# Performance work log

Hardware: AMD Instinct MI355X
Metric: run time of the kernel (lower is better)

The kernel has to match this reference:

```python
"""Two layers of a chunk-causal hybrid streaming encoder (parallel head groups:
Conformer convolution module || DSA indexer-selected sparse attention), followed
in each layer by a SwiGLU FFN, with DeepNorm post-normalisation.

Two request groups share all weights:
  (i)  x_prompt (BATCH, SEQ, D_MODEL): first SEQ frames of new streams, positions 0..SEQ-1.
  (ii) x_sample (DEC_BATCH, DEC_SEQ, D_MODEL): next DEC_SEQ frames of running streams,
       positions PAST_LEN..PAST_LEN+DEC_SEQ-1, with caches
       cache_k, cache_v   (DEPTH, DEC_BATCH, PAST_LEN, N_KV_HEADS, HEAD_DIM)  rotary-applied K, V
       cache_k_idx        (DEPTH, DEC_BATCH, PAST_LEN, IDX_DIM)               rotary-applied indexer keys
       state_conv         (DEPTH, DEC_BATCH, CONV_WIDTH-1, C_CONV)            last GLU-output rows

Returns the tuple
  (y_prompt      (BATCH, SEQ, D_MODEL),
   y_sample      (DEC_BATCH, DEC_SEQ, D_MODEL),
   new_k_p       (DEPTH, BATCH, SEQ, N_KV_HEADS, HEAD_DIM),
   new_v_p       (DEPTH, BATCH, SEQ, N_KV_HEADS, HEAD_DIM),
   new_kidx_p    (DEPTH, BATCH, SEQ, IDX_DIM),
   new_conv_p    (DEPTH, BATCH, CONV_WIDTH-1, C_CONV),
   new_k_s       (DEPTH, DEC_BATCH, DEC_SEQ, N_KV_HEADS, HEAD_DIM),
   new_v_s       (DEPTH, DEC_BATCH, DEC_SEQ, N_KV_HEADS, HEAD_DIM),
   new_kidx_s    (DEPTH, DEC_BATCH, DEC_SEQ, IDX_DIM),
   new_conv_s    (DEPTH, DEC_BATCH, CONV_WIDTH-1, C_CONV))
"""
import jax, jax.numpy as jnp
from jax import lax

D_MODEL = 1024
BATCH = 4
SEQ = 4096
DEPTH = 2
DEC_BATCH = 16
DEC_SEQ = 64
PAST_LEN = 4096

CHUNK = 64
C_CONV = D_MODEL // 2
CONV_WIDTH = 31
HEAD_DIM = 64
N_HEADS = (D_MODEL // 2) // HEAD_DIM
N_KV_HEADS = 2
GROUP = N_HEADS // N_KV_HEADS
ATTN_WIDTH = N_HEADS * HEAD_DIM
MIX_WIDTH = C_CONV + ATTN_WIDTH
N_IDX_HEADS = 8
IDX_DIM = 64
TOPK_MAX = 256
ROPE_THETA = 10000.0
QUERY_BLOCK = 128
D_FF = -(-8 * D_MODEL // (3 * 256)) * 256
IN_DIM = 2 * C_CONV + (N_HEADS + 2 * N_KV_HEADS) * HEAD_DIM + N_IDX_HEADS * IDX_DIM + IDX_DIM + N_IDX_HEADS
ALPHA = (2 * DEPTH) ** 0.25
BETA = (8 * DEPTH) ** -0.25
ATTN_SCALE = HEAD_DIM ** -0.5
IDX_SCALE = IDX_DIM ** -0.5
IDX_HEAD_SCALE = N_IDX_HEADS ** -0.5
LN_EPS = 1e-5


def layer_norm(x, g, b):
    xf = x.astype(jnp.float32)
    mu = jnp.mean(xf, axis=-1, keepdims=True)
    var = jnp.mean(jnp.square(xf - mu), axis=-1, keepdims=True)
    y = (xf - mu) * lax.rsqrt(var + LN_EPS) * g.astype(jnp.float32) + b.astype(jnp.float32)
    return y.astype(x.dtype)


def rope(x, pos):
    half = x.shape[-1] // 2
    inv = ROPE_THETA ** (-jnp.arange(half, dtype=jnp.float32) / half)
    ang = pos.astype(jnp.float32)[:, None] * inv[None, :]
    cos = jnp.cos(ang)[None, :, None, :]
    sin = jnp.sin(ang)[None, :, None, :]
    xf = x.astype(jnp.float32)
    x1, x2 = xf[..., :half], xf[..., half:]
    return jnp.concatenate([x1 * cos - x2 * sin, x2 * cos + x1 * sin], axis=-1).astype(x.dtype)


def conv_mixer(u, conv_state, conv_w, conv_b, ln_g, ln_b):
    full = jnp.concatenate([conv_state.astype(u.dtype), u], axis=1)
    y = lax.conv_general_dilated(full, conv_w[:, None, :].astype(u.dtype), window_strides=(1,),
                                 padding='VALID', dimension_numbers=('NWC', 'WIO', 'NWC'),
                                 feature_group_count=C_CONV) + conv_b
    y = jax.nn.silu(layer_norm(y, ln_g, ln_b))
    return y, full[:, -(CONV_WIDTH - 1):]


def dsa_attention(q, k, v, qi, ki, wi, q_pos, topk):
    B, T = q.shape[0], q.shape[1]
    S = k.shape[1]
    qb = min(QUERY_BLOCK, T)
    nb = T // qb
    key_chunk = jnp.arange(S, dtype=jnp.int32) // CHUNK
    ki32 = ki.astype(jnp.float32)
    bidx = jnp.arange(B)[:, None, None]

    def block(args):
        q_b, qi_b, wi_b, pos_b = args
        q_chunk = pos_b // CHUNK
        admit = key_chunk[None, :] <= q_chunk[:, None]
        dots = jnp.einsum('bqhd,bsd->bqhs', qi_b.astype(jnp.float32), ki32) * IDX_SCALE
        score = jnp.einsum('bqh,bqhs->bqs', wi_b.astype(jnp.float32), jax.nn.relu(dots))
        score = jnp.where(admit[None], score, -jnp.inf)
        _, idx = lax.top_k(score, topk)
        valid = (idx // CHUNK) <= q_chunk[None, :, None]
        kg = k[bidx, idx].astype(jnp.float32)
        vg = v[bidx, idx].astype(jnp.float32)
        qg = q_b.reshape(B, qb, N_KV_HEADS, GROUP, HEAD_DIM).astype(jnp.float32)
        logits = jnp.einsum('bqgrd,bqkgd->bqgrk', qg, kg) * ATTN_SCALE
        logits = jnp.where(valid[:, :, None, None, :], logits, -jnp.inf)
        p = jax.nn.softmax(logits, axis=-1)
        o = jnp.einsum('bqgrk,bqkgd->bqgrd', p, vg)
        return o.reshape(B, qb, ATTN_WIDTH).astype(q.dtype)

    def split(a):
        return jnp.moveaxis(a.reshape((B, nb, qb) + a.shape[2:]), 1, 0)

    out = lax.map(block, (split(q), split(qi), split(wi), q_pos.reshape(nb, qb)))
    return jnp.moveaxis(out, 0, 1).reshape(B, T, ATTN_WIDTH)


def trunk_layer(x, conv_state, k_past, v_past, ki_past,
                w_in, conv_w, conv_b, cln_g, cln_b, w_o, ln1_g, ln1_b,
                w_gate_up, w_down, ln2_g, ln2_b):
    B, T, _ = x.shape
    past = k_past.shape[1]
    pos = jnp.arange(T, dtype=jnp.int32) + past
    sizes = (C_CONV, C_CONV, ATTN_WIDTH, N_KV_HEADS * HEAD_DIM, N_KV_HEADS * HEAD_DIM,
             N_IDX_HEADS * IDX_DIM, IDX_DIM, N_IDX_HEADS)
    points = [sum(sizes[:i + 1]) for i in range(len(sizes) - 1)]
    h = x @ w_in
    a, g, q, k, v, qi, ki, wi = jnp.split(h, points, axis=-1)
    u = a * jax.nn.sigmoid(g)
    conv_out, new_conv = conv_mixer(u, conv_state, conv_w, conv_b, cln_g, cln_b)
    q = rope(q.reshape(B, T, N_HEADS, HEAD_DIM), pos)
    k = rope(k.reshape(B, T, N_KV_HEADS, HEAD_DIM), pos)
    v = v.reshape(B, T, N_KV_HEADS, HEAD_DIM)
    qi = rope(qi.reshape(B, T, N_IDX_HEADS, IDX_DIM), pos)
    ki = rope(ki[:, :, None, :], pos)[:, :, 0]
    wi = wi * IDX_HEAD_SCALE
    k_all = jnp.concatenate([k_past.astype(k.dtype), k], axis=1)
    v_all = jnp.concatenate([v_past.astype(v.dtype), v], axis=1)
    ki_all = jnp.concatenate([ki_past.astype(ki.dtype), ki], axis=1)
    topk = min(TOPK_MAX, k_all.shape[1] // 4)
    attn_out = dsa_attention(q, k_all, v_all, qi, ki_all, wi, pos, topk)
    mix = jnp.concatenate([conv_out, attn_out], axis=-1) @ w_o
    x = layer_norm(ALPHA * x + mix, ln1_g, ln1_b)
    gate, up = jnp.split(x @ w_gate_up, 2, axis=-1)
    ffn = (jax.nn.silu(gate) * up) @ w_down
    x = layer_norm(ALPHA * x + ffn, ln2_g, ln2_b)
    return x, k, v, ki, new_conv


def setup_inputs(seed: int = 0) -> dict:
    key = jax.random.key(seed)
    ks = jax.random.split(key, 20)

    def nrm(k, shape, s):
        return jax.random.normal(k, shape, jnp.float32) * s

    return {
        "x_prompt": nrm(ks[0], (BATCH, SEQ, D_MODEL), 1.0),
        "x_sample": nrm(ks[1], (DEC_BATCH, DEC_SEQ, D_MODEL), 1.0),
        "cache_k": nrm(ks[2], (DEPTH, DEC_BATCH, PAST_LEN, N_KV_HEADS, HEAD_DIM), 1.0),
        "cache_v": nrm(ks[3], (DEPTH, DEC_BATCH, PAST_LEN, N_KV_HEADS, HEAD_DIM), 1.0),
        "cache_k_idx": nrm(ks[4], (DEPTH, DEC_BATCH, PAST_LEN, IDX_DIM), 1.0),
        "state_conv": nrm(ks[5], (DEPTH, DEC_BATCH, CONV_WIDTH - 1, C_CONV), 0.5),
        "w_in": nrm(ks[6], (DEPTH, D_MODEL, IN_DIM), D_MODEL ** -0.5),
        "conv_w": nrm(ks[7], (DEPTH, CONV_WIDTH, C_CONV), CONV_WIDTH ** -0.5),
        "conv_b": nrm(ks[8], (DEPTH, C_CONV), 0.02),
        "conv_ln_g": 1.0 + nrm(ks[9], (DEPTH, C_CONV), 0.02),
        "conv_ln_b": nrm(ks[10], (DEPTH, C_CONV), 0.02),
        "w_o": nrm(ks[11], (DEPTH, MIX_WIDTH, D_MODEL), MIX_WIDTH ** -0.5 * BETA),
        "ln1_g": 1.0 + nrm(ks[12], (DEPTH, D_MODEL), 0.02),
        "ln1_b": nrm(ks[13], (DEPTH, D_MODEL), 0.02),
        "w_gate_up": nrm(ks[14], (DEPTH, D_MODEL, 2 * D_FF), D_MODEL ** -0.5),
        "w_down": nrm(ks[15], (DEPTH, D_FF, D_MODEL), D_FF ** -0.5 * BETA),
        "ln2_g": 1.0 + nrm(ks[16], (DEPTH, D_MODEL), 0.02),
        "ln2_b": nrm(ks[17], (DEPTH, D_MODEL), 0.02),
    }


def reference(x_prompt, x_sample, cache_k, cache_v, cache_k_idx, state_conv,
              w_in, conv_w, conv_b, conv_ln_g, conv_ln_b, w_o, ln1_g, ln1_b,
              w_gate_up, w_down, ln2_g, ln2_b):
    Bp = x_prompt.shape[0]
    dt = x_prompt.dtype
    empty_kv = jnp.zeros((Bp, 0, N_KV_HEADS, HEAD_DIM), dt)
    empty_ki = jnp.zeros((Bp, 0, IDX_DIM), dt)
    zero_conv = jnp.zeros((Bp, CONV_WIDTH - 1, C_CONV), dt)
    hp, hs = x_prompt, x_sample
    kp, vp, kip, cp = [], [], [], []
    ksl, vsl, kisl, csl = [], [], [], []
    for l in range(DEPTH):
        w = (w_in[l], conv_w[l], conv_b[l], conv_ln_g[l], conv_ln_b[l], w_o[l],
             ln1_g[l], ln1_b[l], w_gate_up[l], w_down[l], ln2_g[l], ln2_b[l])
        hp, k1, v1, ki1, c1 = trunk_layer(hp, zero_conv, empty_kv, empty_kv, empty_ki, *w)
        hs, k2, v2, ki2, c2 = trunk_layer(hs, state_conv[l], cache_k[l], cache_v[l], cache_k_idx[l], *w)
        kp.append(k1); vp.append(v1); kip.append(ki1); cp.append(c1)
        ksl.append(k2); vsl.append(v2); kisl.append(ki2); csl.append(c2)
    return (hp, hs,
            jnp.stack(kp), jnp.stack(vp), jnp.stack(kip), jnp.stack(cp),
            jnp.stack(ksl), jnp.stack(vsl), jnp.stack(kisl), jnp.stack(csl))
```

## Files before the change

kernel.hip:

```cpp
#include <hip/hip_runtime.h>
#include <hip/hip_cooperative_groups.h>
#include <cstdio>
#include <cstdint>
namespace cg = cooperative_groups;

#ifndef DUP_PART
#define DUP_PART 0
#endif
#ifndef MK_COOP
#define MK_COOP 1
#endif

typedef unsigned short bf16_t;
typedef short bf16x8 __attribute__((ext_vector_type(8)));
typedef float f32x4 __attribute__((ext_vector_type(4)));
typedef float f32x16 __attribute__((ext_vector_type(16)));
typedef unsigned u32x4 __attribute__((ext_vector_type(4)));

constexpr int DM = 1024, TP = 16384, TSM = 1024, TT = TP + TSM;
constexpr int NIN = 2376, NINP = 2560, DFF = 2816, NGU = 5632;
constexpr int NTHR = 512, NQ = 8;
constexpr int SP = 4096, SS = 4160;
constexpr int LDS_BYTES = NQ * SS * 4 + NQ * 256 * 2;
constexpr float ALPHA = 1.4142135623730951f;
// ... 369 lines not shown
                        uint2 w; w.x = pk_bf16(o1[n][0], o1[n][1]); w.y = pk_bf16(o1[n][2], o1[n][3]);
                        *(uint2*)(kb + d) = w;
                        w.x = pk_bf16(o2[n][0], o2[n][1]); w.y = pk_bf16(o2[n][2], o2[n][3]);
                        *(uint2*)(kb + d + 32) = w;
                    }
                }
            }
        }
    }
};

struct EpiWo {
    static constexpr bool PERM = false, AFTER_DRAIN = false;
    int l;
    __device__ __forceinline__ void operator()(const AccT& acc, const pg8::Unit& u, int wr, int wc, int fr, int fq) const {
        KP& p = kparams();
#pragma unroll
        for (int ai = 0; ai < 2; ++ai)
#pragma unroll
        for (int m = 0; m < 4; ++m) {
            const int row = u.pm * 256 + ai * 128 + wr * 64 + m * 16 + fr;
            const float* xr = (l == 0) ? ((row < TP) ? p.x_prompt + (size_t)row * DM : p.x_sample + (size_t)(row - TP) * DM) : p.F + (size_t)row * DM;
            float* fo = p.F + (size_t)row * DM;
#pragma unroll
            for (int bj = 0; bj < 2; ++bj)
#pragma unroll
            for (int n = 0; n < 2; ++n) {
                const int c = u.pn * 256 + bj * 128 + wc * 32 + n * 16 + fq * 4;
                const float4 x = *(const float4*)(xr + c);
                const pg8::f32x4 a = acc[ai][bj][m][n];
                *(float4*)(fo + c) = make_float4(ALPHA * x.x + a[0], ALPHA * x.y + a[1], ALPHA * x.z + a[2], ALPHA * x.w + a[3]);
            }
        }
    }
};
struct EpiGu {
    static constexpr bool PERM = false, AFTER_DRAIN = false;
    int pad_;
    __device__ __forceinline__ void operator()(const AccT& acc, const pg8::Unit& u, int wr, int wc, int fr, int fq) const {
        KP& p = kparams();
#pragma unroll
        for (int ai = 0; ai < 2; ++ai)
#pragma unroll
        for (int m = 0; m < 4; ++m) {
            const int row = u.pm * 256 + ai * 128 + wr * 64 + m * 16 + fr;
#pragma unroll
            for (int n = 0; n < 2; ++n) {
                float a[4];
#pragma unroll
                for (int j = 0; j < 4; ++j) { const float g = acc[ai][0][m][n][j]; a[j] = g * sigmoidf_(g) * acc[ai][1][m][n][j]; }
                uint2 w; w.x = pk_bf16(a[0], a[1]); w.y = pk_bf16(a[2], a[3]);
                *(uint2*)(p.act + (size_t)row * DFF + 128 * u.pn + 32 * wc + n * 16 + fq * 4) = w;
            }
        }
    }
};
struct EpiDn {
    static constexpr bool PERM = false, AFTER_DRAIN = false;
    int pad_;
    __device__ __forceinline__ void operator()(const AccT& acc, const pg8::Unit& u, int wr, int wc, int fr, int fq) const {
        KP& p = kparams();
#pragma unroll
        for (int ai = 0; ai < 2; ++ai)
#pragma unroll
        for (int m = 0; m < 4; ++m) {
            float* fo = p.F + (size_t)(u.pm * 256 + ai * 128 + wr * 64 + m * 16 + fr) * DM;
#pragma unroll
            for (int bj = 0; bj < 2; ++bj)
#pragma unroll
            for (int n = 0; n < 2; ++n) {
                const int c = u.pn * 256 + bj * 128 + wc * 32 + n * 16 + fq * 4;
                const float4 x = *(const float4*)(fo + c);
                const pg8::f32x4 a = acc[ai][bj][m][n];
                *(float4*)(fo + c) = make_float4(ALPHA * x.x + a[0], ALPHA * x.y + a[1], ALPHA * x.z + a[2], ALPHA * x.w + a[3]);
            }
        }
    }
};
template <class Epi>
__device__ __forceinline__ void gemm_run(const bf16_t* A, const bf16_t* Bt, int M, int N, int K, unsigned char* lds, const Epi& e) {
    pg8::Gemm g; g.A = A; g.Bt = Bt; g.M = M; g.N = N; g.K = K; g.Kl = K;
    pg8::StaticOrder S; S.init(M, N, (int)gridDim.x, (int)blockIdx.x);
    pg8::gemm_phase<Epi, pg8::StaticOrder, true, true>((PG8_LAS unsigned char*)lds, g, S, e);
}
struct OneUnit {
    int has; pg8::Unit u;
    __device__ __forceinline__ bool next(int i, pg8::Unit& o) const { if (i != 0 || !has) return false; o = u; return true; }
    __device__ __forceinline__ void a_ready(const pg8::Unit&) const {}
    __device__ __forceinline__ void done(const pg8::Unit&) const {}
};
struct EpiPart {
    static constexpr bool PERM = false, AFTER_DRAIN = false;
    float* dst;
    __device__ __forceinline__ void operator()(const AccT& acc, const pg8::Unit& u, int wr, int wc, int fr, int fq) const {
#pragma unroll
        for (int ai = 0; ai < 2; ++ai)
#pragma unroll
        for (int m = 0; m < 4; ++m) {
            float* fo = dst + (size_t)(u.pm * 256 + ai * 128 + wr * 64 + m * 16 + fr) * DM;
#pragma unroll
            for (int bj = 0; bj < 2; ++bj)
#pragma unroll
            for (int n = 0; n < 2; ++n) {
                const pg8::f32x4 a = acc[ai][bj][m][n];
                *(float4*)(fo + u.pn * 256 + bj * 128 + wc * 32 + n * 16 + fq * 4) = make_float4(a[0], a[1], a[2], a[3]);
            }
        }
    }
};
__device__ __forceinline__ void gemm_tail(KP& p, const bf16_t* A, const bf16_t* Bt, int K, int nsplit, unsigned char* lds) {
    const int c = blockIdx.x, nitems = 16 * nsplit;
    const int item = c < nitems ? c : 0, tile = item / nsplit, sl = item - tile * nsplit;
    int k0, kl;
    if (K == DM) { k0 = 256 * sl; kl = 256; } else { k0 = 384 * sl; kl = (sl == nsplit - 1) ? 512 : 384; }
    pg8::Gemm g; g.A = A + (size_t)TP * K + k0; g.Bt = Bt + k0; g.M = TSM; g.N = DM; g.K = K; g.Kl = kl;
    OneUnit S; S.has = c < nitems; S.u.pm = tile >> 2; S.u.pn = tile & 3;
    EpiPart e; e.dst = p.part + (size_t)sl * TSM * DM;
    pg8::gemm_phase<EpiPart, OneUnit, false, true>((PG8_LAS unsigned char*)lds, g, S, e);
}

__device__ __forceinline__ void ln_phase(KP& p, int l, int which) {
    const int tid = opaque_tid(), lane = tid & 63, wid = tid >> 6;
    const float* g = (which == 1 ? p.ln1_g : p.ln2_g) + l * DM;
    const float* bb = (which == 1 ? p.ln1_b : p.ln2_b) + l * DM;
    const bool fin = (which == 2 && l == 1);
    for (int row = blockIdx.x * 8 + wid; row < TT; row += gridDim.x * 8) {
        float* fr = p.F + (size_t)row * DM;
        float4 v[4];
        float s = 0.f;
#pragma unroll
        for (int i = 0; i < 4; ++i) v[i] = *(const float4*)(fr + i * 256 + lane * 4);
        if (row >= TP) {
            const int nsp = (which == 1) ? 4 : 7;
            const float* pr = p.part + (size_t)(row - TP) * DM;
#pragma unroll
            for (int i = 0; i < 4; ++i) {
                float4 x = v[i];
                if (which == 1 && l == 0) x = *(const float4*)(p.x_sample + (size_t)(row - TP) * DM + i * 256 + lane * 4);
                float4 a = make_float4(ALPHA * x.x, ALPHA * x.y, ALPHA * x.z, ALPHA * x.w);
                for (int sp = 0; sp < nsp; ++sp) { const float4 q = *(const float4*)(pr + (size_t)sp * TSM * DM + i * 256 + lane * 4); a.x += q.x; a.y += q.y; a.z += q.z; a.w += q.w; }
                v[i] = a;
            }
        }
#pragma unroll
        for (int i = 0; i < 4; ++i) s += (v[i].x + v[i].y) + (v[i].z + v[i].w);
#pragma unroll
        for (int o = 32; o >= 1; o >>= 1) s += __shfl_xor(s, o);
        const float mean = s * (1.0f / 1024.0f);
        float q = 0.f;
#pragma unroll
        for (int i = 0; i < 4; ++i) { const float a = v[i].x - mean, b = v[i].y - mean, c = v[i].z - mean, d = v[i].w - mean; q += (a * a + b * b) + (c * c + d * d); }
#pragma unroll
        for (int o = 32; o >= 1; o >>= 1) q += __shfl_xor(q, o);
        const float rstd = rsqrtf(q * (1.0f / 1024.0f) + LN_EPS);
#pragma unroll
        for (int i = 0; i < 4; ++i) {
            const int c = i * 256 + lane * 4;
            const float4 gg = *(const float4*)(g + c), be = *(const float4*)(bb + c);
            const float4 o = make_float4((v[i].x - mean) * rstd * gg.x + be.x, (v[i].y - mean) * rstd * gg.y + be.y, (v[i].z - mean) * rstd * gg.z + be.z, (v[i].w - mean) * rstd * gg.w + be.w);
            if (fin) *(float4*)(p.out + (size_t)row * DM + c) = o;
            else {
                *(float4*)(fr + c) = o;
                uint2 w; w.x = pk_bf16(o.x, o.y); w.y = pk_bf16(o.z, o.w);
                *(uint2*)(p.ab + (size_t)row * DM + c) = w;
            }
        }
    }
}

__device__ __forceinline__ void conv_unit(KP& p, int l, int cu, unsigned char* lds) {
    const int tid5 = opaque_tid(), hb = tid5 >> 8, tid = tid5 & 255, lane = tid & 63, wid = tid >> 6;
    const int row0 = cu * 16;
    bool isS; int b, t0, pos; tok_decode(row0, isS, b, t0, pos);
    const int seq_row0 = row0 - t0, tb = t0 + 8 * hb;
    unsigned* xs = (unsigned*)(lds + hb * 40960);
    float* red = (float*)(lds + 81920 + hb * 512);
    const unsigned* ug = (const unsigned*)p.u;
    for (int rep = 0; rep < (DUP_PART == 5 ? 2 : 1); ++rep) {
    __syncthreads();
    {
        const int nneg = tb < 30 ? 30 - tb : 0;
#pragma unroll
        for (int i = 0; i < 38; ++i) {
            const int tok = tb - 30 + i;
            const int tokc = tok < 0 ? 0 : tok;
            unsigned v = ug[(size_t)(seq_row0 + tokc) * 256 + tid];
            if (i < 30 && i < nneg) {
                v = 0u;
                if (isS) { const float2 s = *(const float2*)(p.state_conv + ((size_t)(l * 16 + b) * 30 + (30 + tok)) * 512 + 2 * tid); v = pk_bf16(s.x, s.y); }
            }
            xs[i * 256 + tid] = v;
        }
    }
    float cw0[31], cw1[31];
#pragma unroll
    for (int w = 0; w < 31; ++w) { const float2 c = *(const float2*)(p.conv_w + ((size_t)l * 31 + w) * 512 + 2 * tid); cw0[w] = c.x; cw1[w] = c.y; }
    const float2 cb = *(const float2*)(p.conv_b + l * 512 + 2 * tid);
#pragma unroll 2
    for (int t = 0; t < 8; ++t) {
        float a0 = cb.x, a1 = cb.y;
        const unsigned* xr = xs + t * 256 + tid;
#pragma unroll
        for (int w = 0; w < 31; ++w) { const unsigned v = xr[w * 256]; a0 += bf_lo(v) * cw0[w]; a1 += bf_hi(v) * cw1[w]; }
        float s = a0 + a1, q = a0 * a0 + a1 * a1;
#pragma unroll
        for (int o = 32; o >= 1; o >>= 1) { s += __shfl_xor(s, o); q += __shfl_xor(q, o); }
        if (lane == 0) { red[(wid * 8 + t) * 2] = s; red[(wid * 8 + t) * 2 + 1] = q; }
        xs[t * 256 + tid] = pk_bf16(a0, a1);
    }
    __syncthreads();
    const float2 lg = *(const float2*)(p.cln_g + l * 512 + 2 * tid);
    const float2 lb = *(const float2*)(p.cln_b + l * 512 + 2 * tid);
#pragma unroll 4
    for (int t = 0; t < 8; ++t) {
        const float s = (red[t * 2] + red[(8 + t) * 2]) + (red[(16 + t) * 2] + red[(24 + t) * 2]);
        const float q = (red[t * 2 + 1] + red[(8 + t) * 2 + 1]) + (red[(16 + t) * 2 + 1] + red[(24 + t) * 2 + 1]);
        const float mean = s * (1.0f / 512.0f);
        const float var = fmaxf(q * (1.0f / 512.0f) - mean * mean, 0.f);
        const float rstd = rsqrtf(var + LN_EPS);
        const unsigned v = xs[t * 256 + tid];
        float a = (bf_lo(v) - mean) * rstd * lg.x + lb.x, c = (bf_hi(v) - mean) * rstd * lg.y + lb.y;
        a = a * sigmoidf_(a); c = c * sigmoidf_(c);
        *(unsigned*)(p.ab + (size_t)(row0 + 8 * hb + t) * DM + 2 * tid) = pk_bf16(a, c);
    }
    __syncthreads();
    }
}

__device__ __forceinline__ void attn_unit(KP& p, int isS, int b, int t0, unsigned char* lds) {
    const int tid = opaque_tid(), lane = tid & 63, wid = tid >> 6, r = lane & 31, hh = lane >> 5;
    unsigned* sc = (unsigned*)lds;
    unsigned short* idxl = (unsigned short*)(lds + NQ * SS * 4) + wid * 256;
    const int row0 = isS ? TP + b * 64 + t0 : b * 4096 + t0;
    const int S = isS ? SS : ((t0 >> 6) + 1) * 64;
    const bf16_t* KI = isS ? p.kis + (size_t)b * SS * 64 : p.kip + (size_t)b * SP * 64;
    const bf16_t* Kc = isS ? p.ks + (size_t)b * SS * 128 : p.kp + (size_t)b * SP * 128;
    const bf16_t* Vc = isS ? p.vs + (size_t)b * SS * 128 : p.vp + (size_t)b * SP * 128;
    __syncthreads();
    {
        bf16x8 qf[2][4];
#pragma unroll
        for (int gq = 0; gq < 2; ++gq)
#pragma unroll
            for (int ks = 0; ks < 4; ++ks) qf[gq][ks] = *(const bf16x8*)(p.qi + (size_t)(row0 + 4 * gq + (r >> 3)) * 512 + (r & 7) * 64 + ks * 16 + hh * 8);
        float w[8][4];
#pragma unroll
        for (int q = 0; q < 8; ++q) { const float4 t = *(const float4*)(p.wi + (size_t)(row0 + q) * 8 + 4 * hh); w[q][0] = t.x; w[q][1] = t.y; w[q][2] = t.z; w[q][3] = t.w; }
        const int ntile = S >> 5;
        auto ldk = [&](int kt, bf16x8 (&kf)[4]) {
            const bf16_t* kr = KI + (size_t)(kt * 32 + r) * 64 + hh * 8;
#pragma unroll
            for (int ks = 0; ks < 4; ++ks) kf[ks] = *(const bf16x8*)(kr + ks * 16);
        };
        auto comp = [&](int kt, const bf16x8 (&kf)[4]) {
#pragma unroll
            for (int gq = 0; gq < 2; ++gq) {
                f32x16 d;
#pragma unroll
                for (int i = 0; i < 16; ++i) d[i] = 0.f;
#pragma unroll
                for (int ks = 0; ks < 4; ++ks) d = __builtin_amdgcn_mfma_f32_32x32x16_bf16(qf[gq][ks], kf[ks], d, 0, 0, 0);
                float s[4];
#pragma unroll
                for (int q = 0; q < 4; ++q) {
                    const float* wq = w[4 * gq + q];
                    s[q] = (wq[0] * fmaxf(d[4 * q], 0.f) + wq[1] * fmaxf(d[4 * q + 1], 0.f)) + (wq[2] * fmaxf(d[4 * q + 2], 0.f) + wq[3] * fmaxf(d[4 * q + 3], 0.f));
                    s[q] += __shfl_xor(s[q], 32);
                    s[q] += 0.0f;
                }
                const float a0 = hh ? s[2] : s[0], a1 = hh ? s[3] : s[1];
                sc[(4 * gq + hh * 2) * SS + kt * 32 + r] = tokey(a0);
                sc[(4 * gq + hh * 2 + 1) * SS + kt * 32 + r] = tokey(a1);
            }
        };
        for (int rep = 0; rep < (DUP_PART == 1 ? 2 : 1); ++rep) {
        bf16x8 k0[4], k1[4], k2[4], k3[4];
        int kt = wid;
        if (kt < ntile) ldk(kt, k0);
        if (kt + 8 < ntile) ldk(kt + 8, k1);
        if (kt + 16 < ntile) ldk(kt + 16, k2);
        for (; kt < ntile; kt += 32) {
            if (kt + 24 < ntile) ldk(kt + 24, k3);
            comp(kt, k0);
            if (kt + 32 < ntile) ldk(kt + 32, k0);
            if (kt + 8 < ntile) comp(kt + 8, k1);
            if (kt + 40 < ntile) ldk(kt + 40, k1);
            if (kt + 16 < ntile) comp(kt + 16, k2);
            if (kt + 48 < ntile) ldk(kt + 48, k2);
            if (kt + 24 < ntile) comp(kt + 24, k3);
        }
        }
    }
    __syncthreads();
    const int Ksel = S < 256 ? S : 256;
    for (int rep = 0; rep < (DUP_PART == 2 ? 2 : 1); ++rep)
    if (S <= 256) {
        for (int i = lane; i < S; i += 64) idxl[i] = (unsigned short)i;
    } else {
        unsigned key[65];
        const unsigned* myr = sc + wid * SS;
        const int nslot = S >> 6;
#pragma unroll
        for (int s = 0; s < 65; ++s) key[s] = (s < nslot) ? myr[s * 64 + lane] : 0u;
        unsigned P = 0; bool exact = false;
        for (int bit = 31; bit >= 0; --bit) {
            const unsigned C = P | (1u << bit);
            int cnt = 0;
#pragma unroll
            for (int sg = 0; sg < 13; ++sg) {
                if (sg * 5 < nslot) {
#pragma unroll
                    for (int s = sg * 5; s < sg * 5 + 5; ++s) cnt += __builtin_popcountll(__ballot(key[s] >= C));
                }
            }
            if (cnt >= 256) { P = C; if (cnt == 256) { exact = true; break; } }
        }
        const unsigned Tg = exact ? P - 1u : P;
        const unsigned long long lt = (1ull << lane) - 1ull;
        int base = 0;
#pragma unroll
        for (int sg = 0; sg < 13; ++sg) {
            if (sg * 5 < nslot) {
#pragma unroll
                for (int s = sg * 5; s < sg * 5 + 5; ++s) {
                    const bool g = key[s] > Tg;
                    const unsigned long long m = __ballot(g);
                    if (g) idxl[base + __builtin_popcountll(m & lt)] = (unsigned short)(s * 64 + lane);
                    base += __builtin_popcountll(m);
                }
            }
        }
        const int need = 256 - base;
        if (need > 0) {
            int tb = 0;
#pragma unroll
            for (int s = 0; s < 65; ++s) {
                const bool e = (key[s] == Tg) && (s < nslot);
                const unsigned long long m = __ballot(e);
                const int rk = tb + __builtin_popcountll(m & lt);
                if (e && rk < need) idxl[base + rk] = (unsigned short)(s * 64 + lane);
                tb += __builtin_popcountll(m);
            }
        }
    }
    const int row = row0 + wid;
    float* Pl = (float*)(sc + wid * SS);
    for (int rep = 0; rep < (DUP_PART == 3 ? 2 : 1); ++rep) {
    {
        bf16x8 qa[8];
#pragma unroll
        for (int ks = 0; ks < 8; ++ks) {
            const int kk = ks * 16 + hh * 8, g = kk >> 6, d = kk & 63;
            const bool valid = (r < 8) && ((r >> 2) == g);
            bf16x8 z;
#pragma unroll
            for (int j = 0; j < 8; ++j) z[j] = 0;
            qa[ks] = valid ? *(const bf16x8*)(p.q + (size_t)row * 512 + r * 64 + d) : z;
        }
        auto ldq = [&](int tile, bf16x8 (&kf)[8]) {
            const int key = tile * 32 + r;
            const int id = (key < Ksel) ? (int)idxl[key] : 0;
            const bf16_t* kr = Kc + (size_t)id * 128 + hh * 8;
#pragma unroll
            for (int ks = 0; ks < 8; ++ks) kf[ks] = *(const bf16x8*)(kr + ks * 16);
        };
        auto cmq = [&](int tile, const bf16x8 (&kf)[8]) {
            const int key = tile * 32 + r;
            f32x16 d;
#pragma unroll
            for (int i = 0; i < 16; ++i) d[i] = 0.f;
#pragma unroll
            for (int ks = 0; ks < 8; ++ks) d = __builtin_amdgcn_mfma_f32_32x32x16_bf16(qa[ks], kf[ks], d, 0, 0, 0);
            const bool ok = key < Ksel;
            *(float4*)(Pl + key * 8 + 4 * hh) = make_float4(ok ? d[0] : -INFINITY, ok ? d[1] : -INFINITY, ok ? d[2] : -INFINITY, ok ? d[3] : -INFINITY);
        };
        bf16x8 k0[8], k1[8], k2[8], k3[8];
        ldq(0, k0); ldq(1, k1); ldq(2, k2);
        ldq(3, k3); cmq(0, k0);
        ldq(4, k0); cmq(1, k1);
        ldq(5, k1); cmq(2, k2);
        ldq(6, k2); cmq(3, k3);
        ldq(7, k3); cmq(4, k0);
        cmq(5, k1); cmq(6, k2); cmq(7, k3);
    }
    {
        float lg[8][4];
#pragma unroll
        for (int tile = 0; tile < 8; ++tile) { const float4 t = *(const float4*)(Pl + (tile * 32 + r) * 8 + 4 * hh); lg[tile][0] = t.x; lg[tile][1] = t.y; lg[tile][2] = t.z; lg[tile][3] = t.w; }
#pragma unroll
        for (int i = 0; i < 4; ++i) {
            float mx = lg[0][i];
#pragma unroll
            for (int tile = 1; tile < 8; ++tile) mx = fmaxf(mx, lg[tile][i]);
#pragma unroll
            for (int o = 16; o >= 1; o >>= 1) mx = fmaxf(mx, __shfl_xor(mx, o));
            float sm = 0.f;
#pragma unroll
            for (int tile = 0; tile < 8; ++tile) { lg[tile][i] = exp2f(lg[tile][i] - mx); sm += lg[tile][i]; }
#pragma unroll
            for (int o = 16; o >= 1; o >>= 1) sm += __shfl_xor(sm, o);
            const float inv = 1.0f / sm;
#pragma unroll
            for (int tile = 0; tile < 8; ++tile) lg[tile][i] *= inv;
        }
#pragma unroll
        for (int tile = 0; tile < 8; ++tile) *(float4*)(Pl + (tile * 32 + r) * 8 + 4 * hh) = make_float4(lg[tile][0], lg[tile][1], lg[tile][2], lg[tile][3]);
    }
    }
    {
        const int sub = lane & 15, kq = lane >> 4, g = sub >> 3;
        typedef float f32x2 __attribute__((ext_vector_type(2)));
        f32x2 acc[4][4];
#pragma unroll
        for (int h = 0; h < 4; ++h)
#pragma unroll
            for (int i = 0; i < 4; ++i) acc[h][i] = (f32x2){0.f, 0.f};
        for (int rep = 0; rep < (DUP_PART == 4 ? 2 : 1); ++rep) {
        auto ldv = [&](int k0, u32x4 (&v)[8]) {
#pragma unroll
            for (int j = 0; j < 8; ++j) { const int id = idxl[k0 + 4 * j + kq]; v[j] = *(const u32x4*)(Vc + (size_t)id * 128 + sub * 8); }
        };
        auto cmv = [&](int k0, const u32x4 (&v)[8]) {
#pragma unroll
            for (int j = 0; j < 8; ++j) {
                const float4 pp = *(const float4*)(Pl + (k0 + 4 * j + kq) * 8 + 4 * g);
                const float ph[4] = {pp.x, pp.y, pp.z, pp.w};
#pragma unroll
                for (int i = 0; i < 4; ++i) {
                    const f32x2 vv = (f32x2){bf_lo(v[j][i]), bf_hi(v[j][i])};
#pragma unroll
                    for (int h = 0; h < 4; ++h) acc[h][i] += vv * ph[h];
                }
            }
        };
        u32x4 v0[8], v1[8], v2[8], v3[8];
        ldv(0, v0);
        if (32 < Ksel) ldv(32, v1);
        if (64 < Ksel) ldv(64, v2);
#pragma unroll 1
        for (int k0 = 0; k0 < Ksel; k0 += 128) {
            if (k0 + 96 < Ksel) ldv(k0 + 96, v3);
            cmv(k0, v0);
            if (k0 + 128 < Ksel) ldv(k0 + 128, v0);
            if (k0 + 32 < Ksel) cmv(k0 + 32, v1);
            if (k0 + 160 < Ksel) ldv(k0 + 160, v1);
            if (k0 + 64 < Ksel) cmv(k0 + 64, v2);
            if (k0 + 192 < Ksel) ldv(k0 + 192, v2);
            if (k0 + 96 < Ksel) cmv(k0 + 96, v3);
        }
        }
#pragma unroll
        for (int h = 0; h < 4; ++h)
#pragma unroll
            for (int i = 0; i < 4; ++i) {
                float x = acc[h][i].x, y = acc[h][i].y;
                x += __shfl_xor(x, 16); y += __shfl_xor(y, 16);
                x += __shfl_xor(x, 32); y += __shfl_xor(y, 32);
                if (DUP_PART == 4) { x *= 0.5f; y *= 0.5f; }
                acc[h][i] = (f32x2){x, y};
            }
        if (kq == 0) {
#pragma unroll
            for (int h = 0; h < 4; ++h) {
                u32x4 w;
                w.x = pk_bf16(acc[h][0].x, acc[h][0].y); w.y = pk_bf16(acc[h][1].x, acc[h][1].y);
                w.z = pk_bf16(acc[h][2].x, acc[h][2].y); w.w = pk_bf16(acc[h][3].x, acc[h][3].y);
                *(u32x4*)(p.ab + (size_t)row * DM + 512 + (4 * g + h) * 64 + (sub & 7) * 8) = w;
            }
        }
    }
}

__device__ __forceinline__ void mixer_unit(KP& p, int l, int pair, int u, unsigned char* lds) {
    if (u < 544) {
        int isS, b, t0;
        if (u < 32) { isS = 1; b = 4 * pair + (u >> 3); t0 = (u & 7) * 8; }
        else { const int j = u - 32; isS = 0; b = pair; t0 = (63 - (j >> 3)) * 64 + (j & 7) * 8; }
        attn_unit(p, isS, b, t0, lds);
    } else { const int j = u - 544; conv_unit(p, l, (j < 256) ? pair * 256 + j : 1024 + pair * 16 + (j - 256), lds); }
}
__device__ __forceinline__ void mixer_phase(KP& p, int l, unsigned char* lds) {
    const int G = gridDim.x;
    const bool fast = (G == 256);
    const int x = blockIdx.x & 7, jb = blockIdx.x >> 3, rb = (x & 1) * 32 + jb;
    const int nrd = fast ? 13 : (4 * 816 + G - 1) / G;
    for (int rd = 0; rd < nrd; ++rd) {
        int pair, u; bool valid;
        if (fast) { u = rd * 64 + ((rd & 1) ? (63 - rb) : rb); pair = x >> 1; valid = u < 816; }
        else { const int i = rd * G + (int)blockIdx.x; valid = i < 4 * 816; pair = i / 816; u = i - pair * 816; }
        if (valid) mixer_unit(p, l, pair, u, lds);
    }
}

#define XB_TMO      128
#define XB_XCNT(j)  (256  + 64 * (j))
#define XB_XSUB(j)  (1280 + 64 * (j))
#define XB_XGEN(j)  (2304 + 64 * (j))
#define XB_TOP      3328
#define XB_TOPGEN   3392
#define XCD_BAR_WORDS 3456
#define XB_SPIN_CAP (1u << 20)
__device__ __forceinline__ unsigned xb_ld(unsigned* p)              { return __hip_atomic_load(p, __ATOMIC_RELAXED, __HIP_MEMORY_SCOPE_AGENT); }
__device__ __forceinline__ unsigned xb_add(unsigned* p, unsigned v) { return __hip_atomic_fetch_add(p, v, __ATOMIC_RELAXED, __HIP_MEMORY_SCOPE_AGENT); }
__device__ __forceinline__ unsigned xb_xcc_id() { return (unsigned)__builtin_amdgcn_s_getreg((3 << 11) | 20) & 0xFu; }
#define XB_SPIN(cond, bar) do { unsigned _sp = 0; while (cond) { __builtin_amdgcn_s_sleep(1); \
    if ((++_sp & 255u) == 0u) { if (xb_ld(&(bar)[XB_TMO])) break; if (_sp > XB_SPIN_CAP) { atomicAdd(&(bar)[XB_TMO], 1u); break; } } } } while (0)
struct XcdBarrier { unsigned* bar; unsigned x; volatile unsigned* st; };
__device__ __forceinline__ XcdBarrier xcd_barrier_post(unsigned* bar, volatile unsigned* st) {
    XcdBarrier b; b.bar = bar; b.x = xb_xcc_id(); b.st = st;
    if (threadIdx.x == 0) (void)xb_add(&bar[XB_XCNT(b.x)], 1u);
    return b;
}
__device__ __forceinline__ void xcd_barrier_complete(unsigned* bar, unsigned x, unsigned& nloc, unsigned& nx) {
    const unsigned G = gridDim.x * gridDim.y * gridDim.z;
    unsigned sum, cnt, mine, sp = 0u;
    for (;;) {
        sum = 0u; cnt = 0u; mine = 0u;
#pragma unroll
        for (unsigned j = 0; j < 16; ++j) { const unsigned c = xb_ld(&bar[XB_XCNT(j)]); sum += c; cnt += (c > 0u) ? 1u : 0u; mine = (j == x) ? c : mine; }
        if (sum == G) break;
        __builtin_amdgcn_s_sleep(1);
        if ((++sp & 255u) == 0u) { if (xb_ld(&bar[XB_TMO])) break; if (sp > XB_SPIN_CAP) { atomicAdd(&bar[XB_TMO], 1u); break; } }
    }
    nloc = mine > 0u ? mine : 1u; nx = cnt > 0u ? cnt : 1u;
}
__device__ __forceinline__ void xcd_barrier(const XcdBarrier& b) {
    asm volatile("s_waitcnt vmcnt(0)" ::: "memory");
    __syncthreads();
    if (threadIdx.x == 0) {
        unsigned* bar = b.bar;
        __builtin_amdgcn_s_waitcnt(0);
        unsigned nloc = b.st[0], nx = b.st[1];
        if (nloc == 0u) { xcd_barrier_complete(bar, b.x, nloc, nx); b.st[0] = nloc; b.st[1] = nx; }
        const unsigned old = xb_add(&bar[XB_XSUB(b.x)], 1u);
        const unsigned gen = old / nloc;
        if (old + 1u == (gen + 1u) * nloc) {
            __builtin_amdgcn_fence(__ATOMIC_RELEASE, "agent");
            asm volatile("s_waitcnt vmcnt(0)" ::: "memory");
            const unsigned og = xb_add(&bar[XB_TOP], 1u);
            const unsigned tg = og / nx;
            if (og + 1u == (tg + 1u) * nx) xb_add(&bar[XB_TOPGEN], 1u);
            else XB_SPIN(xb_ld(&bar[XB_TOPGEN]) == tg, bar);
            __builtin_amdgcn_fence(__ATOMIC_ACQUIRE, "agent");
            xb_add(&bar[XB_XGEN(b.x)], 1u);
            asm volatile("s_waitcnt vmcnt(0)" ::: "memory");
        } else {
            XB_SPIN(xb_ld(&bar[XB_XGEN(b.x)]) == gen, bar);
            __builtin_amdgcn_fence(__ATOMIC_ACQUIRE, "agent");
            asm volatile("s_waitcnt vmcnt(0)" ::: "memory");
        }
    }
    __syncthreads();
}

__device__ __forceinline__ void run_phase(KP& p, int ph, unsigned char* lds) {
#ifndef TEST_K
    if (ph == 0) { phase0(p, lds); return; }
#else
    if (TEST_K == 7) { phase0(p, lds); return; }
#endif
    const int l = (ph - 1) / 7, k = (ph - 1) % 7;
#ifdef TEST_K
    if (k != TEST_K) return;
#endif
    switch (k) {
        case 0: { EpiIn e{l}; gemm_run(p.ab, p.win_t + (size_t)l * NINP * DM, TT, NINP, DM, lds, e); } break;
        case 1: mixer_phase(p, l, lds); break;
        case 2: { EpiWo e{l}; gemm_run(p.ab, p.wo_t + (size_t)l * DM * DM, TP, DM, DM, lds, e); __syncthreads(); gemm_tail(p, p.ab, p.wo_t + (size_t)l * DM * DM, DM, 4, lds); } break;
        case 3: ln_phase(p, l, 1); if (l == 0) convert_cache(p, 1); break;
        case 4: { EpiGu e{0}; gemm_run(p.ab, p.wgu_t + (size_t)l * NGU * DM, TT, NGU, DM, lds, e); } break;
        case 5: { EpiDn e{0}; gemm_run(p.act, p.wdn_t + (size_t)l * DM * DFF, TP, DM, DFF, lds, e); __syncthreads(); gemm_tail(p, p.act, p.wdn_t + (size_t)l * DM * DFF, DFF, 7, lds); } break;
        case 6: ln_phase(p, l, 2); break;
    }
}

__global__ void __launch_bounds__(512, 2) mk(Params p, int ph_lo, int ph_hi) {
    extern __shared__ __attribute__((aligned(16))) unsigned char lds[];
#if MK_COOP
    volatile unsigned* st = (volatile unsigned*)(lds + LDS_BYTES);
    if (threadIdx.x == 0) { st[0] = 0u; st[1] = 0u; st[2] = 0u; st[3] = 0u; }
    __syncthreads();
    XcdBarrier xb = xcd_barrier_post(kparams().bar, st);
#endif
    for (int ph = ph_lo; ph < ph_hi; ++ph) {
        int reps = 1;
#ifdef DUP_K
        if (ph > 0 && (ph - 1) % 7 == DUP_K) reps = 2;
        if (ph == 0 && DUP_K == 7) reps = 2;
#endif
        for (int rp = 0; rp < reps; ++rp) { run_phase(kparams(), ph, lds); __syncthreads(); }
#if MK_COOP
        if (ph + 1 < ph_hi) xcd_barrier(xb);
#endif
    }
}

static inline size_t al256(size_t x) { return (x + 255) & ~(size_t)255; }

extern "C" void kernel_launch(void* const* d_in, const int* in_sizes, int n_in, void* d_out, int out_size, void* d_ws, size_t ws_size, hipStream_t stream) {
    static int grid = 0;
    if (grid == 0) {
        int dev = 0, cus = 0, per_cu = 0;
        hipGetDevice(&dev);
        hipDeviceGetAttribute(&cus, hipDeviceAttributeMultiprocessorCount, dev);
        if (hipFuncSetAttribute((const void*)mk, hipFuncAttributeMaxDynamicSharedMemorySize, LDS_BYTES + 16) != hipSuccess) { fprintf(stderr, "hipFuncSetAttribute failed\n"); grid = -1; return; }
        hipOccupancyMaxActiveBlocksPerMultiprocessor(&per_cu, (const void*)mk, NTHR, LDS_BYTES + 16);
        if (per_cu < 1) { fprintf(stderr, "occupancy query says %d\n", per_cu); grid = -1; return; }
        if (per_cu > 1) per_cu = 1;
        grid = cus * per_cu;
        fprintf(stderr, "grid %d (cus %d x %d)\n", grid, cus, per_cu);
    }
    if (grid < 0) return;
    Params p{};
    const float* const* in = (const float* const*)d_in;
    p.x_prompt = in[0]; p.x_sample = in[1]; p.cache_k = in[2]; p.cache_v = in[3]; p.cache_ki = in[4]; p.state_conv = in[5];
    p.w_in = in[6]; p.conv_w = in[7]; p.conv_b = in[8]; p.cln_g = in[9]; p.cln_b = in[10]; p.w_o = in[11]; p.ln1_g = in[12]; p.ln1_b = in[13];
    p.w_gu = in[14]; p.w_dn = in[15]; p.ln2_g = in[16]; p.ln2_b = in[17];
    p.out = (float*)d_out;
    unsigned char* w = (unsigned char*)d_ws; size_t off = 0;
    auto take = [&](size_t bytes) { unsigned char* r = w + off; off = al256(off + bytes); return r; };
    p.win_t = (bf16_t*)take((size_t)2 * NINP * DM * 2);
    p.wo_t = (bf16_t*)take((size_t)2 * DM * DM * 2);
    p.wgu_t = (bf16_t*)take((size_t)2 * NGU * DM * 2);
    p.wdn_t = (bf16_t*)take((size_t)2 * DM * DFF * 2);
    p.trig = (float2*)take((size_t)SS * 32 * 8);
    p.kp = (bf16_t*)take((size_t)4 * SP * 128 * 2); p.vp = (bf16_t*)take((size_t)4 * SP * 128 * 2); p.kip = (bf16_t*)take((size_t)4 * SP * 64 * 2);
    p.ks = (bf16_t*)take((size_t)16 * SS * 128 * 2); p.vs = (bf16_t*)take((size_t)16 * SS * 128 * 2); p.kis = (bf16_t*)take((size_t)16 * SS * 64 * 2);
    p.ab = (bf16_t*)take((size_t)TT * DM * 2);
    p.F = (float*)take((size_t)TT * DM * 4);
    unsigned char* big = take((size_t)TT * DFF * 2);
    p.act = (bf16_t*)big;
    p.u = (bf16_t*)big; p.q = (bf16_t*)(big + (size_t)TT * 512 * 2); p.qi = (bf16_t*)(big + (size_t)2 * TT * 512 * 2); p.wi = (float*)(big + (size_t)3 * TT * 512 * 2);
    p.bar = (unsigned*)take((size_t)XCD_BAR_WORDS * 4);
    p.part = (float*)take((size_t)7 * TSM * DM * 4);
    if (off > ws_size) { fprintf(stderr, "workspace too small: need %zu have %zu\n", off, ws_size); return; }
#if MK_COOP
    if (hipMemsetAsync(p.bar, 0, (size_t)XCD_BAR_WORDS * 4, stream) != hipSuccess) { fprintf(stderr, "memset failed\n"); return; }
    int lo = 0, hi = 15;
    void* args[] = {&p, &lo, &hi};
    hipError_t e = hipLaunchCooperativeKernel((const void*)mk, dim3(grid), dim3(NTHR), args, LDS_BYTES + 16, stream);
    if (e != hipSuccess) fprintf(stderr, "cooperative launch failed: %s (grid %d)\n", hipGetErrorString(e), grid);
#else
    for (int ph = 0; ph < 15; ++ph) hipLaunchKernelGGL(mk, dim3(grid), dim3(NTHR), LDS_BYTES + 16, stream, p, ph, ph + 1);
#endif
}
```

Measured before the change: 2.304 ms.

## Use MFMA for sparse PV, prefilter top-k candidates, dynamic mixer scheduling

The decode-side sparse attention now stages the gathered K and V tiles in swizzled LDS. It computes PV with 16x16x32 bf16 MFMA using transposed LDS reads, replacing the scalar FMA accumulation and cross-lane reductions. Probabilities are stored as bf16, which loses some precision. The top-k radix select first estimates a threshold from a sample of the keys, then runs the exact select on at most 1024 compacted candidates, falling back to the full path otherwise. Mixer work units are now handed out through per-layer atomic counters instead of a static round-robin, adding atomics and extra barriers in exchange for load balance.

```diff
diff --git a/kernel.hip b/kernel.hip
--- a/kernel.hip
+++ b/kernel.hip
@@ -695,6 +695,86 @@
         const int nslot = S >> 6;
 #pragma unroll
         for (int s = 0; s < 65; ++s) key[s] = (s < nslot) ? myr[s * 64 + lane] : 0u;
+        const unsigned long long lt = (1ull << lane) - 1ull;
+        bool filt = false; unsigned Pv = 0u; int ncand = 0;
+        if (nslot >= 20) {
+            const float mm = 65792.0f / (float)S;
+            const int rs = (int)(mm + 3.0f * sqrtf(mm) + 6.5f);
+            for (int bit = 31; bit >= 0; --bit) {
+                const unsigned C = Pv | (1u << bit);
+                const int c = __builtin_popcountll(__ballot(key[0] >= C)) + __builtin_popcountll(__ballot(key[5] >= C)) + __builtin_popcountll(__ballot(key[10] >= C)) + __builtin_popcountll(__ballot(key[15] >= C));
+                if (c >= rs) Pv = C;
+            }
+            int ca = 0;
+#pragma unroll
+            for (int sg = 0; sg < 13; ++sg) {
+                if (sg * 5 < nslot) {
+#pragma unroll
+                    for (int s = sg * 5; s < sg * 5 + 5; ++s) ca += __builtin_popcountll(__ballot(key[s] >= Pv));
+                }
+            }
+            if (ca >= 256 && ca <= 1024) { filt = true; ncand = ca; }
+        }
+        if (filt) {
+            unsigned* candk = (unsigned*)(sc + wid * SS);
+            unsigned short* candi = (unsigned short*)(candk + 1024);
+            int cb = 0;
+#pragma unroll
+            for (int sg = 0; sg < 13; ++sg) {
+                if (sg * 5 < nslot) {
+#pragma unroll
+                    for (int s = sg * 5; s < sg * 5 + 5; ++s) {
+                        const bool g = key[s] >= Pv;
+                        const unsigned long long m = __ballot(g);
+                        if (g) { const int pos = cb + __builtin_popcountll(m & lt); candk[pos] = key[s]; candi[pos] = (unsigned short)(s * 64 + lane); }
+                        cb += __builtin_popcountll(m);
+                    }
+                }
+            }
+            unsigned ck[16];
+#pragma unroll
+            for (int j = 0; j < 16; ++j) ck[j] = (j * 64 + lane < ncand) ? candk[j * 64 + lane] : 0u;
+            const int ncs = (ncand + 63) >> 6;
+            unsigned P = 0; bool exact = false;
+            for (int bit = 31; bit >= 0; --bit) {
+                const unsigned C = P | (1u << bit);
+                int cnt = 0;
+#pragma unroll
+                for (int jg = 0; jg < 4; ++jg) {
+                    if (jg * 4 < ncs) {
+#pragma unroll
+                        for (int j = jg * 4; j < jg * 4 + 4; ++j) cnt += __builtin_popcountll(__ballot(ck[j] >= C));
+                    }
+                }
+                if (cnt >= 256) { P = C; if (cnt == 256) { exact = true; break; } }
+            }
+            const unsigned Tg = exact ? P - 1u : P;
+            int base = 0;
+#pragma unroll
+            for (int jg = 0; jg < 4; ++jg) {
+                if (jg * 4 < ncs) {
+#pragma unroll
+                    for (int j = jg * 4; j < jg * 4 + 4; ++j) {
+                        const bool g = ck[j] > Tg;
+                        const unsigned long long m = __ballot(g);
+                        if (g) idxl[base + __builtin_popcountll(m & lt)] = candi[j * 64 + lane];
+                        base += __builtin_popcountll(m);
+                    }
+                }
+            }
+            const int need = 256 - base;
+            if (need > 0) {
+                int tb = 0;
+#pragma unroll
+                for (int j = 0; j < 16; ++j) {
+                    const bool e = (ck[j] == Tg) && (j * 64 + lane < ncand);
+                    const unsigned long long m = __ballot(e);
+                    const int rk = tb + __builtin_popcountll(m & lt);
+                    if (e && rk < need) idxl[base + rk] = candi[j * 64 + lane];
+                    tb += __builtin_popcountll(m);
+                }
+            }
+        } else {
         unsigned P = 0; bool exact = false;
         for (int bit = 31; bit >= 0; --bit) {
             const unsigned C = P | (1u << bit);
@@ -709,7 +789,6 @@
             if (cnt >= 256) { P = C; if (cnt == 256) { exact = true; break; } }
         }
         const unsigned Tg = exact ? P - 1u : P;
-        const unsigned long long lt = (1ull << lane) - 1ull;
         int base = 0;
 #pragma unroll
         for (int sg = 0; sg < 13; ++sg) {
@@ -735,10 +814,18 @@
                 tb += __builtin_popcountll(m);
             }
         }
+        }
     }
     const int row = row0 + wid;
-    float* Pl = (float*)(sc + wid * SS);
-    for (int rep = 0; rep < (DUP_PART == 3 ? 2 : 1); ++rep) {
+    unsigned char* Tl = (unsigned char*)(sc + wid * SS);
+    bf16_t* Pb = (bf16_t*)(Tl + 8192);
+    const int sub = lane & 15, kq = lane >> 4;
+#define LDT(base, tile, v) do { _Pragma("unroll") for (int j = 0; j < 8; ++j) { const int key_ = (tile) * 32 + 4 * j + kq; const int id_ = (key_ < Ksel) ? (int)idxl[key_] : 0; \
+        v[j] = *(const u32x4*)((base) + (size_t)id_ * 128 + sub * 8); } } while (0)
+#define STK(v) do { _Pragma("unroll") for (int j = 0; j < 8; ++j) { const int rr_ = 4 * j + kq; *(u32x4*)(Tl + rr_ * 256 + ((sub ^ (rr_ & 15)) << 4)) = v[j]; } } while (0)
+#define STV(v) do { _Pragma("unroll") for (int j = 0; j < 8; ++j) { const int rr_ = 4 * j + kq; *(u32x4*)(Tl + rr_ * 256 + ((sub ^ (((rr_ & 3) << 2) | ((rr_ >> 2) & 3))) << 4)) = v[j]; } } while (0)
+    for (int rep3 = 0; rep3 < (DUP_PART == 3 ? 2 : 1); ++rep3) {
+    f32x4 lg[8];
     {
         bf16x8 qa[8];
 #pragma unroll
@@ -750,36 +837,30 @@
             for (int j = 0; j < 8; ++j) z[j] = 0;
             qa[ks] = valid ? *(const bf16x8*)(p.q + (size_t)row * 512 + r * 64 + d) : z;
         }
-        auto ldq = [&](int tile, bf16x8 (&kf)[8]) {
-            const int key = tile * 32 + r;
-            const int id = (key < Ksel) ? (int)idxl[key] : 0;
-            const bf16_t* kr = Kc + (size_t)id * 128 + hh * 8;
-#pragma unroll
-            for (int ks = 0; ks < 8; ++ks) kf[ks] = *(const bf16x8*)(kr + ks * 16);
+        auto cmq = [&](int tile) -> f32x4 {
+            f32x16 d;
+#pragma unroll
+            for (int i = 0; i < 16; ++i) d[i] = 0.f;
+#pragma unroll
+            for (int ks = 0; ks < 8; ++ks) {
+                const bf16x8 kf = *(const bf16x8*)(Tl + r * 256 + (((ks * 2 + hh) ^ (r & 15)) << 4));
+                d = __builtin_amdgcn_mfma_f32_32x32x16_bf16(qa[ks], kf, d, 0, 0, 0);
+            }
+            const bool ok = tile * 32 + r < Ksel;
+            return (f32x4){ok ? d[0] : -INFINITY, ok ? d[1] : -INFINITY, ok ? d[2] : -INFINITY, ok ? d[3] : -INFINITY};
         };
-        auto cmq = [&](int tile, const bf16x8 (&kf)[8]) {
-            const int key = tile * 32 + r;
-            f32x16 d;
-#pragma unroll
-            for (int i = 0; i < 16; ++i) d[i] = 0.f;
-#pragma unroll
-            for (int ks = 0; ks < 8; ++ks) d = __builtin_amdgcn_mfma_f32_32x32x16_bf16(qa[ks], kf[ks], d, 0, 0, 0);
-            const bool ok = key < Ksel;
-            *(float4*)(Pl + key * 8 + 4 * hh) = make_float4(ok ? d[0] : -INFINITY, ok ? d[1] : -INFINITY, ok ? d[2] : -INFINITY, ok ? d[3] : -INFINITY);
-        };
-        bf16x8 k0[8], k1[8], k2[8], k3[8];
-        ldq(0, k0); ldq(1, k1); ldq(2, k2);
-        ldq(3, k3); cmq(0, k0);
-        ldq(4, k0); cmq(1, k1);
-        ldq(5, k1); cmq(2, k2);
-        ldq(6, k2); cmq(3, k3);
-        ldq(7, k3); cmq(4, k0);
-        cmq(5, k1); cmq(6, k2); cmq(7, k3);
-    }
+        u32x4 k0[8], k1[8], k2[8], k3[8];
+        LDT(Kc, 0, k0); LDT(Kc, 1, k1); LDT(Kc, 2, k2);
+        LDT(Kc, 3, k3); STK(k0); lg[0] = cmq(0);
+        LDT(Kc, 4, k0); STK(k1); lg[1] = cmq(1);
+        LDT(Kc, 5, k1); STK(k2); lg[2] = cmq(2);
+        LDT(Kc, 6, k2); STK(k3); lg[3] = cmq(3);
+        LDT(Kc, 7, k3); STK(k0); lg[4] = cmq(4);
+        STK(k1); lg[5] = cmq(5); STK(k2); lg[6] = cmq(6); STK(k3); lg[7] = cmq(7);
+    }
+    u32x4 v0[8], v1[8], v2[8], v3[8];
+    LDT(Vc, 0, v0); LDT(Vc, 1, v1); LDT(Vc, 2, v2);
     {
-        float lg[8][4];
-#pragma unroll
-        for (int tile = 0; tile < 8; ++tile) { const float4 t = *(const float4*)(Pl + (tile * 32 + r) * 8 + 4 * hh); lg[tile][0] = t.x; lg[tile][1] = t.y; lg[tile][2] = t.z; lg[tile][3] = t.w; }
 #pragma unroll
         for (int i = 0; i < 4; ++i) {
             float mx = lg[0][i];
@@ -794,73 +875,48 @@
             for (int o = 16; o >= 1; o >>= 1) sm += __shfl_xor(sm, o);
             const float inv = 1.0f / sm;
 #pragma unroll
-            for (int tile = 0; tile < 8; ++tile) lg[tile][i] *= inv;
-        }
-#pragma unroll
-        for (int tile = 0; tile < 8; ++tile) *(float4*)(Pl + (tile * 32 + r) * 8 + 4 * hh) = make_float4(lg[tile][0], lg[tile][1], lg[tile][2], lg[tile][3]);
-    }
+            for (int tile = 0; tile < 8; ++tile) Pb[(4 * hh + i) * 256 + tile * 32 + r] = (bf16_t)(pk_bf16(lg[tile][i] * inv, 0.f) & 0xffffu);
+        }
     }
     {
-        const int sub = lane & 15, kq = lane >> 4, g = sub >> 3;
-        typedef float f32x2 __attribute__((ext_vector_type(2)));
-        f32x2 acc[4][4];
-#pragma unroll
-        for (int h = 0; h < 4; ++h)
-#pragma unroll
-            for (int i = 0; i < 4; ++i) acc[h][i] = (f32x2){0.f, 0.f};
-        for (int rep = 0; rep < (DUP_PART == 4 ? 2 : 1); ++rep) {
-        auto ldv = [&](int k0, u32x4 (&v)[8]) {
-#pragma unroll
-            for (int j = 0; j < 8; ++j) { const int id = idxl[k0 + 4 * j + kq]; v[j] = *(const u32x4*)(Vc + (size_t)id * 128 + sub * 8); }
+        f32x4 acc[8];
+#pragma unroll
+        for (int ct = 0; ct < 8; ++ct) acc[ct] = (f32x4){0.f, 0.f, 0.f, 0.f};
+        const unsigned tl_off = (unsigned)(size_t)((PG8_LAS unsigned char*)Tl);
+        const int g4 = lane >> 4, tq = (lane & 15) >> 2, tp = lane & 3;
+        const int ra = 8 * g4 + tq, rb = ra + 4;
+        const int xa = ((ra & 3) << 2) | ((ra >> 2) & 3), xb2 = ((rb & 3) << 2) | ((rb >> 2) & 3);
+        auto pvt = [&](int tile) {
+            const bf16x8 a = *(const bf16x8*)(Pb + (lane & 7) * 256 + tile * 32 + (lane >> 4) * 8);
+#pragma unroll
+            for (int ct = 0; ct < 8; ++ct) {
+                const int ch = 2 * ct + (tp >> 1);
+                const unsigned a0 = tl_off + ra * 256 + ((ch ^ xa) << 4) + 8 * (tp & 1);
+                const unsigned a1 = tl_off + rb * 256 + ((ch ^ xb2) << 4) + 8 * (tp & 1);
+                typedef short s16x4 __attribute__((ext_vector_type(4)));
+                s16x4 t0, t1;
+                asm volatile("ds_read_b64_tr_b16 %0, %2\n\tds_read_b64_tr_b16 %1, %3\n\ts_waitcnt lgkmcnt(0)" : "=&v"(t0), "=&v"(t1) : "v"(a0), "v"(a1) : "memory");
+                bf16x8 b; b[0] = t0[0]; b[1] = t0[1]; b[2] = t0[2]; b[3] = t0[3]; b[4] = t1[0]; b[5] = t1[1]; b[6] = t1[2]; b[7] = t1[3];
+                acc[ct] = __builtin_amdgcn_mfma_f32_16x16x32_bf16(a, b, acc[ct], 0, 0, 0);
+            }
         };
-        auto cmv = [&](int k0, const u32x4 (&v)[8]) {
-#pragma unroll
-            for (int j = 0; j < 8; ++j) {
-                const float4 pp = *(const float4*)(Pl + (k0 + 4 * j + kq) * 8 + 4 * g);
-                const float ph[4] = {pp.x, pp.y, pp.z, pp.w};
-#pragma unroll
-                for (int i = 0; i < 4; ++i) {
-                    const f32x2 vv = (f32x2){bf_lo(v[j][i]), bf_hi(v[j][i])};
-#pragma unroll
-                    for (int h = 0; h < 4; ++h) acc[h][i] += vv * ph[h];
-                }
-            }
-        };
-        u32x4 v0[8], v1[8], v2[8], v3[8];
-        ldv(0, v0);
-        if (32 < Ksel) ldv(32, v1);
-        if (64 < Ksel) ldv(64, v2);
-#pragma unroll 1
-        for (int k0 = 0; k0 < Ksel; k0 += 128) {
-            if (k0 + 96 < Ksel) ldv(k0 + 96, v3);
-            cmv(k0, v0);
-            if (k0 + 128 < Ksel) ldv(k0 + 128, v0);
-            if (k0 + 32 < Ksel) cmv(k0 + 32, v1);
-            if (k0 + 160 < Ksel) ldv(k0 + 160, v1);
-            if (k0 + 64 < Ksel) cmv(k0 + 64, v2);
-            if (k0 + 192 < Ksel) ldv(k0 + 192, v2);
-            if (k0 + 96 < Ksel) cmv(k0 + 96, v3);
-        }
-        }
-#pragma unroll
-        for (int h = 0; h < 4; ++h)
-#pragma unroll
-            for (int i = 0; i < 4; ++i) {
-                float x = acc[h][i].x, y = acc[h][i].y;
-                x += __shfl_xor(x, 16); y += __shfl_xor(y, 16);
-                x += __shfl_xor(x, 32); y += __shfl_xor(y, 32);
-                if (DUP_PART == 4) { x *= 0.5f; y *= 0.5f; }
-                acc[h][i] = (f32x2){x, y};
-            }
-        if (kq == 0) {
-#pragma unroll
-            for (int h = 0; h < 4; ++h) {
-                u32x4 w;
-                w.x = pk_bf16(acc[h][0].x, acc[h][0].y); w.y = pk_bf16(acc[h][1].x, acc[h][1].y);
-                w.z = pk_bf16(acc[h][2].x, acc[h][2].y); w.w = pk_bf16(acc[h][3].x, acc[h][3].y);
-                *(u32x4*)(p.ab + (size_t)row * DM + 512 + (4 * g + h) * 64 + (sub & 7) * 8) = w;
-            }
-        }
+        LDT(Vc, 3, v3); STV(v0); pvt(0);
+        LDT(Vc, 4, v0); STV(v1); pvt(1);
+        LDT(Vc, 5, v1); STV(v2); pvt(2);
+        LDT(Vc, 6, v2); STV(v3); pvt(3);
+        LDT(Vc, 7, v3); STV(v0); pvt(4);
+        STV(v1); pvt(5); STV(v2); pvt(6); STV(v3); pvt(7);
+        if (g4 < 2) {
+#pragma unroll
+            for (int c4 = 0; c4 < 4; ++c4) {
+                f32x4 olo = acc[c4], ohi = acc[4 + c4];
+                asm volatile("" : "+v"(olo), "+v"(ohi));
+                const f32x4 o = g4 ? ohi : olo;
+#pragma unroll
+                for (int j = 0; j < 4; ++j) p.ab[(size_t)row * DM + 512 + (4 * g4 + j) * 64 + 16 * c4 + (lane & 15)] = (bf16_t)(pk_bf16(o[j], 0.f) & 0xffffu);
+            }
+        }
+    }
     }
 }
 
@@ -873,15 +929,20 @@
     } else { const int j = u - 544; conv_unit(p, l, (j < 256) ? pair * 256 + j : 1024 + pair * 16 + (j - 256), lds); }
 }
 __device__ __forceinline__ void mixer_phase(KP& p, int l, unsigned char* lds) {
-    const int G = gridDim.x;
-    const bool fast = (G == 256);
-    const int x = blockIdx.x & 7, jb = blockIdx.x >> 3, rb = (x & 1) * 32 + jb;
-    const int nrd = fast ? 13 : (4 * 816 + G - 1) / G;
-    for (int rd = 0; rd < nrd; ++rd) {
-        int pair, u; bool valid;
-        if (fast) { u = rd * 64 + ((rd & 1) ? (63 - rb) : rb); pair = x >> 1; valid = u < 816; }
-        else { const int i = rd * G + (int)blockIdx.x; valid = i < 4 * 816; pair = i / 816; u = i - pair * 816; }
-        if (valid) mixer_unit(p, l, pair, u, lds);
+    const int tid = opaque_tid();
+    volatile unsigned* st = (volatile unsigned*)(lds + LDS_BYTES);
+    const unsigned xcc = (unsigned)__builtin_amdgcn_s_getreg((3 << 11) | 20) & 7u;
+    for (int pp = 0; pp < 4; ++pp) {
+        const int pair = (int)((xcc >> 1) + pp) & 3;
+        unsigned* ctr = p.bar + 3456 + (l * 4 + pair) * 16;
+        for (;;) {
+            __syncthreads();
+            if (tid == 0) st[2] = __hip_atomic_fetch_add(ctr, 1u, __ATOMIC_RELAXED, __HIP_MEMORY_SCOPE_AGENT);
+            __syncthreads();
+            const unsigned u = st[2];
+            if (u >= 816u) break;
+            mixer_unit(p, l, pair, (int)u, lds);
+        }
     }
 }
 
@@ -1024,11 +1085,11 @@
     unsigned char* big = take((size_t)TT * DFF * 2);
     p.act = (bf16_t*)big;
     p.u = (bf16_t*)big; p.q = (bf16_t*)(big + (size_t)TT * 512 * 2); p.qi = (bf16_t*)(big + (size_t)2 * TT * 512 * 2); p.wi = (float*)(big + (size_t)3 * TT * 512 * 2);
-    p.bar = (unsigned*)take((size_t)XCD_BAR_WORDS * 4);
+    p.bar = (unsigned*)take((size_t)(XCD_BAR_WORDS + 128) * 4);
     p.part = (float*)take((size_t)7 * TSM * DM * 4);
     if (off > ws_size) { fprintf(stderr, "workspace too small: need %zu have %zu\n", off, ws_size); return; }
 #if MK_COOP
-    if (hipMemsetAsync(p.bar, 0, (size_t)XCD_BAR_WORDS * 4, stream) != hipSuccess) { fprintf(stderr, "memset failed\n"); return; }
+    if (hipMemsetAsync(p.bar, 0, (size_t)(XCD_BAR_WORDS + 128) * 4, stream) != hipSuccess) { fprintf(stderr, "memset failed\n"); return; }
     int lo = 0, hi = 15;
     void* args[] = {&p, &lo, &hi};
     hipError_t e = hipLaunchCooperativeKernel((const void*)mk, dim3(grid), dim3(NTHR), args, LDS_BYTES + 16, stream);
```

Result: faster. 2.161 ms (-6.2%).
